# Kernel optimization log

Hardware: AMD Instinct MI355X
Metric: run time of the kernel (lower is better)

Reference implementation:

```python
"""Hybrid bidirectional encoder block: parallel GLA + Mamba-2 (SSD) branches with per-branch sigmoid merge gates, then a SwiGLU FFN.

Inputs:
  x_prompt (BATCH, SEQ, D_MODEL)
  x_sample (DEC_BATCH, DEC_SEQ, D_MODEL)
  per-layer weights stacked on a leading DEPTH axis, plus one final RMSNorm gain.
Outputs:
  (y_prompt (BATCH, SEQ, D_MODEL), y_sample (DEC_BATCH, DEC_SEQ, D_MODEL))

Per layer:
  u = RMSNorm(x)
  P = u @ W_in, one combined projection whose columns feed every head group
  GLA branch (4 heads, dk=64, dv=128):
    low-rank forget gates, one per direction
    forward (inclusive) + backward (exclusive) chunked gated linear attention
    per-head RMSNorm, then swish output gate
  SSD branch (16 heads, head dim 64, 4 B/C groups, state 64):
    centred depthwise conv on x/B/C, then SiLU
    forward (inclusive) + backward (exclusive) chunked SSD, each direction with its own dt/A
    D skip term, then gated RMSNorm with SiLU(z)
  merge: m = sig(g1) * (o_gla @ Wb1) + sig(g2) * (o_ssd @ Wb2)
  x = x + m @ W_out
  x = x + SwiGLU(RMSNorm(x))
Final RMSNorm.
"""
import math
import jax, jax.numpy as jnp
from jax import lax
import numpy as np

D_MODEL = 1024
BATCH = 4
SEQ = 4096
DEPTH = 1
DEC_BATCH = 16
DEC_SEQ = 4096

GLA_HEADS = 4
GLA_DK = 64
GLA_DV = 128
GLA_QK = GLA_HEADS * GLA_DK
GLA_V = GLA_HEADS * GLA_DV
GLA_GATE_RANK = 16
GLA_GATE_NORM = 16.0
GLA_CHUNK = 64
SSM_HEAD_DIM = 64
SSM_INNER = 1024
SSM_HEADS = SSM_INNER // SSM_HEAD_DIM
SSM_GROUPS = 4
SSM_HPG = SSM_HEADS // SSM_GROUPS
SSM_STATE = 64
SSM_CONV = 5
SSM_CHUNK = 128
SSM_XBC = SSM_INNER + 2 * SSM_GROUPS * SSM_STATE
D_FF = ((8 * D_MODEL // 3 + 255) // 256) * 256
EPS = 1e-6
IN_SIZES = (GLA_QK, GLA_QK, GLA_V, GLA_V, GLA_GATE_RANK, GLA_GATE_RANK,
            SSM_INNER, SSM_XBC, SSM_HEADS, SSM_HEADS, D_MODEL, D_MODEL)
IN_COLS = sum(IN_SIZES)


def rmsnorm(x, w):
    xf = x.astype(jnp.float32)
    xf = xf * lax.rsqrt(jnp.mean(xf * xf, axis=-1, keepdims=True) + EPS)
    return (xf * w.astype(jnp.float32)).astype(x.dtype)


def split_cols(t, sizes):
    idx = np.cumsum(np.array(sizes))[:-1].tolist()
    return jnp.split(t, idx, axis=-1)


def bidir(fn, fwd_args, bwd_args):
    """Forward scan is inclusive of the diagonal; the backward scan runs on the flipped
    sequence and is strictly exclusive, so each token is counted once."""
    rev = lambda t: jnp.flip(t, axis=1)
    return fn(*fwd_args, True) + rev(fn(*[rev(a) for a in bwd_args], False))


def gla_scan(q, k, v, log_g, inclusive):
    """Chunked gated linear attention.

    Recurrence: S_t = diag(a_t) S_{t-1} + k_t^T v_t and o_t = q_t S_t.
    Shapes: q, k, log_g are (b, L, h, dk); v is (b, L, h, dv).
    """
    b, L, h, dk = q.shape
    dv = v.shape[-1]
    Q = GLA_CHUNK
    c = L // Q
    q = q.reshape(b, c, Q, h, dk)
    k = k.reshape(b, c, Q, h, dk)
    v = v.reshape(b, c, Q, h, dv)
    g_cs = jnp.cumsum(log_g.reshape(b, c, Q, h, dk), axis=2)
    q_dec = q * jnp.exp(g_cs)
    att = jnp.einsum('bclhd,bcshd->bchls', q_dec, k * jnp.exp(-g_cs))
    mask = jnp.tril(jnp.ones((Q, Q), dtype=bool), 0 if inclusive else -1)
    att = jnp.where(mask, att, 0.0)
    o = jnp.einsum('bchls,bcshv->bclhv', att, v)
    g_end = g_cs[:, :, -1]
    states = jnp.einsum('bclhd,bclhv->bchdv', k * jnp.exp(g_end[:, :, None] - g_cs), v)

    def step(s, inp):
        dec, st = inp
        return dec[..., None] * s + st, s

    _, s_in = lax.scan(step, jnp.zeros((b, h, dk, dv), q.dtype),
                       (jnp.moveaxis(jnp.exp(g_end), 1, 0), jnp.moveaxis(states, 1, 0)))
    o = o + jnp.einsum('bclhd,cbhdv->bclhv', q_dec, s_in)
    return o.reshape(b, L, h, dv)


def ssd_scan(xh, log_a, bm, cm, inclusive):
    """Chunked Mamba-2 SSD with scalar per-head decay and grouped B/C.

    Shapes: xh is (b, L, g, j, p) and already dt-scaled; log_a is (b, L, g, j);
    bm and cm are (b, L, g, n).
    """
    b, L, g, j, p = xh.shape
    n = bm.shape[-1]
    Q = SSM_CHUNK
    c = L // Q
    xh = xh.reshape(b, c, Q, g, j, p)
    bm = bm.reshape(b, c, Q, g, n)
    cm = cm.reshape(b, c, Q, g, n)
    a_cs = jnp.cumsum(log_a.reshape(b, c, Q, g, j), axis=2)
    a_t = jnp.moveaxis(a_cs, 2, -1)
    mask = jnp.tril(jnp.ones((Q, Q), dtype=bool), 0 if inclusive else -1)
    decay = jnp.exp(jnp.where(mask, a_t[..., :, None] - a_t[..., None, :], -jnp.inf))
    cb = jnp.einsum('bclgn,bcsgn->bcgls', cm, bm)
    y = jnp.einsum('bcgls,bcgjls,bcsgjp->bclgjp', cb, decay, xh)
    a_end = a_cs[:, :, -1]
    states = jnp.einsum('bclgn,bclgj,bclgjp->bcgjpn', bm, jnp.exp(a_end[:, :, None] - a_cs), xh)

    def step(s, inp):
        dec, st = inp
        return dec[..., None, None] * s + st, s

    _, s_in = lax.scan(step, jnp.zeros((b, g, j, p, n), xh.dtype),
                       (jnp.moveaxis(jnp.exp(a_end), 1, 0), jnp.moveaxis(states, 1, 0)))
    y = y + jnp.einsum('bclgn,cbgjpn,bclgj->bclgjp', cm, s_in, jnp.exp(a_cs))
    return y.reshape(b, L, g, j, p)


def mixer(u, w_in, gla_up_f, gla_bias_f, gla_up_b, gla_bias_b, gla_norm_w, conv_w, conv_b,
          dt_bias_f, dt_bias_b, a_log_f, a_log_b, d_skip, ssm_norm_w, w_br_gla, w_br_ssm, w_out):
    b, L, _ = u.shape
    proj = (u @ w_in).astype(jnp.float32)
    q, k, v, og, rf, rb, z, xbc, dtf, dtb, gate_gla, gate_ssm = split_cols(proj, IN_SIZES)

    q = q.reshape(b, L, GLA_HEADS, GLA_DK) * (GLA_DK ** -0.5)
    k = k.reshape(b, L, GLA_HEADS, GLA_DK)
    v = v.reshape(b, L, GLA_HEADS, GLA_DV)
    lg_f = (jax.nn.log_sigmoid(rf @ gla_up_f + gla_bias_f) / GLA_GATE_NORM).reshape(b, L, GLA_HEADS, GLA_DK)
    lg_b = (jax.nn.log_sigmoid(rb @ gla_up_b + gla_bias_b) / GLA_GATE_NORM).reshape(b, L, GLA_HEADS, GLA_DK)
    lg_f = lg_f.astype(jnp.float32)
    lg_b = lg_b.astype(jnp.float32)
    o_gla = bidir(gla_scan, (q, k, v, lg_f), (q, k, v, lg_b))
    o_gla = rmsnorm(o_gla, gla_norm_w).reshape(b, L, GLA_V) * jax.nn.silu(og)

    xbc = lax.conv_general_dilated(
        xbc, conv_w[:, None, :].astype(jnp.float32),
        window_strides=(1,),
        padding=((SSM_CONV // 2, SSM_CONV // 2),),
        dimension_numbers=('NWC', 'WIO', 'NWC'),
        feature_group_count=SSM_XBC)
    xbc = jax.nn.silu(xbc + conv_b)
    xs, bm, cm = split_cols(xbc, (SSM_INNER, SSM_GROUPS * SSM_STATE, SSM_GROUPS * SSM_STATE))
    xs = xs.reshape(b, L, SSM_GROUPS, SSM_HPG, SSM_HEAD_DIM)
    bm = bm.reshape(b, L, SSM_GROUPS, SSM_STATE)
    cm = cm.reshape(b, L, SSM_GROUPS, SSM_STATE)

    def dir_inputs(dt_raw, dt_bias, a_log):
        dt = jax.nn.softplus(dt_raw + dt_bias).astype(jnp.float32).reshape(b, L, SSM_GROUPS, SSM_HPG)
        a = -jnp.exp(a_log.astype(jnp.float32)).reshape(SSM_GROUPS, SSM_HPG)
        return (xs * dt[..., None], dt * a, bm, cm)

    y = bidir(ssd_scan, dir_inputs(dtf, dt_bias_f, a_log_f), dir_inputs(dtb, dt_bias_b, a_log_b))
    y = y + d_skip.reshape(SSM_GROUPS, SSM_HPG)[:, :, None] * xs
    y = rmsnorm(y.reshape(b, L, SSM_INNER) * jax.nn.silu(z), ssm_norm_w)

    m = jax.nn.sigmoid(gate_gla) * (o_gla @ w_br_gla) + jax.nn.sigmoid(gate_ssm) * (y @ w_br_ssm)
    return (m @ w_out).astype(u.dtype)


def swiglu(u, w_gate, w_up, w_down):
    return (jax.nn.silu(u @ w_gate) * (u @ w_up)) @ w_down


def setup_inputs(seed: int = 0) -> dict:
    key = jax.random.key(seed)
    ks = iter(jax.random.split(key, 32))
    f32 = jnp.float32

    def nrm(shape, scale):
        return jax.random.normal(next(ks), shape, f32) * scale

    def gain(shape):
        return 1.0 + 0.02 * jax.random.normal(next(ks), shape, f32)

    def dt_bias(shape):
        dt = jnp.exp(jax.random.uniform(next(ks), shape, f32, math.log(1e-3), math.log(1e-1)))
        return dt + jnp.log(-jnp.expm1(-dt))

    def a_log(shape):
        return jnp.log(jax.random.uniform(next(ks), shape, f32, 1.0, 16.0))

    Dp = DEPTH
    return {
        "x_prompt": jax.random.normal(next(ks), (BATCH, SEQ, D_MODEL), f32),
        "x_sample": jax.random.normal(next(ks), (DEC_BATCH, DEC_SEQ, D_MODEL), f32),
        "norm_mix_w": gain((Dp, D_MODEL)),
        "w_in": nrm((Dp, D_MODEL, IN_COLS), D_MODEL ** -0.5),
        "gla_up_f": nrm((Dp, GLA_GATE_RANK, GLA_QK), GLA_GATE_RANK ** -0.5),
        "gla_bias_f": nrm((Dp, GLA_QK), 0.1),
        "gla_up_b": nrm((Dp, GLA_GATE_RANK, GLA_QK), GLA_GATE_RANK ** -0.5),
        "gla_bias_b": nrm((Dp, GLA_QK), 0.1),
        "gla_norm_w": gain((Dp, GLA_DV)),
        "conv_w": nrm((Dp, SSM_CONV, SSM_XBC), SSM_CONV ** -0.5),
        "conv_b": nrm((Dp, SSM_XBC), 0.02),
        "dt_bias_f": dt_bias((Dp, SSM_HEADS)),
        "dt_bias_b": dt_bias((Dp, SSM_HEADS)),
        "a_log_f": a_log((Dp, SSM_HEADS)),
        "a_log_b": a_log((Dp, SSM_HEADS)),
        "d_skip": gain((Dp, SSM_HEADS)),
        "ssm_norm_w": gain((Dp, SSM_INNER)),
        "w_br_gla": nrm((Dp, GLA_V, D_MODEL), GLA_V ** -0.5),
        "w_br_ssm": nrm((Dp, SSM_INNER, D_MODEL), SSM_INNER ** -0.5),
        "w_out": nrm((Dp, D_MODEL, D_MODEL), D_MODEL ** -0.5),
        "norm_ffn_w": gain((Dp, D_MODEL)),
        "w_ffn_gate": nrm((Dp, D_MODEL, D_FF), D_MODEL ** -0.5),
        "w_ffn_up": nrm((Dp, D_MODEL, D_FF), D_MODEL ** -0.5),
        "w_ffn_down": nrm((Dp, D_FF, D_MODEL), D_FF ** -0.5),
        "norm_final_w": gain((D_MODEL,)),
    }


def reference(x_prompt, x_sample, norm_mix_w, w_in, gla_up_f, gla_bias_f, gla_up_b, gla_bias_b,
              gla_norm_w, conv_w, conv_b, dt_bias_f, dt_bias_b, a_log_f, a_log_b, d_skip,
              ssm_norm_w, w_br_gla, w_br_ssm, w_out, norm_ffn_w, w_ffn_gate, w_ffn_up,
              w_ffn_down, norm_final_w):
    def run(x):
        for l in range(DEPTH):
            u = rmsnorm(x, norm_mix_w[l])
            x = x + mixer(u, w_in[l], gla_up_f[l], gla_bias_f[l], gla_up_b[l], gla_bias_b[l],
                          gla_norm_w[l], conv_w[l], conv_b[l], dt_bias_f[l], dt_bias_b[l],
                          a_log_f[l], a_log_b[l], d_skip[l], ssm_norm_w[l], w_br_gla[l],
                          w_br_ssm[l], w_out[l])
            x = x + swiglu(rmsnorm(x, norm_ffn_w[l]), w_ffn_gate[l], w_ffn_up[l], w_ffn_down[l]).astype(x.dtype)
        return rmsnorm(x, norm_final_w)

    y_prompt = run(x_prompt)
    y_sample = run(x_sample)
    return (y_prompt, y_sample)
```

## Files before the change

kernel.hip:

```cpp
#include <hip/hip_runtime.h>
#include <hip/hip_cooperative_groups.h>
#include <cstdio>
namespace cg = cooperative_groups;

namespace pg8 {
#define PG8_LAS __attribute__((address_space(3)))
typedef unsigned short bf16_t;
typedef short bf16x8 __attribute__((ext_vector_type(8)));
typedef float f32x4 __attribute__((ext_vector_type(4)));
typedef unsigned u32x4 __attribute__((ext_vector_type(4)));
constexpr int BM = 256, BK = 64, HALF = 128, HTB = HALF * BK * 2  , STAGE_BYTES = 8 * HTB, NXCD = 8, WGM = 8;

__host__ __device__ __forceinline__ int lds_byte(int r, int c) { const int st = (r >> 4) * 2 + (c >> 5), rr = r & 15, cc = c & 31, ob = rr * 64 + cc * 2; return st * 1024 + (ob ^ (((ob >> 9) & 1) << 5)); }
__host__ __device__ __forceinline__ void stage_rc(int b, int& R, int& C) { const int st = b / 1024, sb = b % 1024, swz = sb ^ (((sb >> 9) & 1) << 5); R = (st >> 1) * 16 + swz / 64; C = (st & 1) * 32 + (swz % 64) / 2; }
__host__ __device__ __forceinline__ int perm32(int rho) { const int n = rho >> 4, i = rho & 15; return 8 * (i >> 2) + 4 * n + (i & 3); }

struct Unit { int pm, pn; };
struct Gemm { const bf16_t* A; const bf16_t* Bt; int M, N, K; };

struct StaticOrder {
    int nM, nN, nwg, G, c;
    __host__ __device__ void init(int M, int N, int G_, int c_) { nM = M / BM; nN = N / BM; nwg = nM * nN; G = G_; c = c_; }
    __host__ __device__ bool next(int i, Unit& u) const {
        const long L = (long)i * G + c; if (L >= nwg) return false;
// ... 135 lines not shown
typedef unsigned u32x4 __attribute__((ext_vector_type(4)));
typedef unsigned u32x2 __attribute__((ext_vector_type(2)));
typedef unsigned short u16x4 __attribute__((ext_vector_type(4)));
using pg8::cvt_pk_bf16;

constexpr int DM = 1024, NTOK = 81920, MH = 49152  , NSEQH = 12, NPTOK = 16384, PC = 6208, DFF = 2816;
constexpr int PASS_ROW0[2] = {0, 49152}, PASS_ROWS[2] = {49152, 32768}, PASS_SEQ[2] = {12, 8};
constexpr int C_Q = 0, C_K = 256, C_V = 512, C_OG = 1024, C_RF = 1536, C_Z = 1568, C_XBC = 2592, C_BM = 3616, C_CM = 3872, C_DTF = 4128, C_DTB = 4144, C_G1 = 4160, C_G2 = 5184;
constexpr float EPS = 1e-6f;
constexpr int XCD_BAR_WORDS_ = 3456;

constexpr size_t WS_WIN = 0;
constexpr size_t WS_WB1 = WS_WIN + (size_t)6400 * 1024 * 2;
constexpr size_t WS_WB2 = WS_WB1 + (size_t)1024 * 512 * 2;
constexpr size_t WS_WOUT = WS_WB2 + (size_t)1024 * 1024 * 2;
constexpr size_t WS_WGU = WS_WOUT + (size_t)1024 * 1024 * 2;
constexpr size_t WS_WD = WS_WGU + (size_t)5632 * 1024 * 2;
constexpr size_t WS_RSS1 = WS_WD + (size_t)1024 * 2816 * 2;
constexpr size_t WS_RSS2 = WS_RSS1 + (size_t)NTOK * 4;
constexpr size_t WS_RSSY = WS_RSS2 + (size_t)NTOK * 4;
constexpr size_t WS_GDEC = WS_RSSY + (size_t)NTOK * 4;
constexpr size_t WS_SDEC = WS_GDEC + (size_t)NSEQH * 64 * 2 * 4 * 64 * 4;
constexpr size_t WS_PROJ = WS_SDEC + (size_t)NSEQH * 32 * 2 * 16 * 4;
constexpr size_t WS_U = WS_PROJ + (size_t)MH * PC * 2;
constexpr size_t WS_OG = WS_U;
constexpr size_t WS_Y = WS_U + (size_t)MH * 512 * 2;
constexpr size_t WS_ST = WS_U + (size_t)MH * 1536 * 2;
constexpr size_t WS_GS = WS_ST;
constexpr size_t WS_SS = WS_ST + (size_t)MH * 2048;
constexpr size_t WS_T = WS_ST;
constexpr size_t WS_MM = WS_ST + (size_t)MH * 2048;
constexpr size_t WS_X1B = WS_U;
constexpr size_t WS_BAR = WS_ST + (size_t)MH * 4096;
constexpr size_t WS_END = WS_BAR + (size_t)XCD_BAR_WORDS_ * 4;
static_assert(WS_PROJ % 256 == 0 && WS_U % 256 == 0 && WS_ST % 256 == 0 && WS_END < (size_t)1020 * 1000 * 1000, "ws map");

struct Params {
    const float* xp; const float* xs; const float* norm_mix_w; const float* w_in; const float* gla_up_f; const float* gla_bias_f; const float* gla_up_b; const float* gla_bias_b;
    const float* gla_norm_w; const float* conv_w; const float* conv_b; const float* dt_bias_f; const float* dt_bias_b; const float* a_log_f; const float* a_log_b; const float* d_skip;
    const float* ssm_norm_w; const float* w_br_gla; const float* w_br_ssm; const float* w_out; const float* norm_ffn_w; const float* w_ffn_gate; const float* w_ffn_up; const float* w_ffn_down;
    const float* norm_final_w; float* out; unsigned char* ws;
};

__device__ __forceinline__ float bf2f(unsigned short b) { return __uint_as_float(((unsigned)b) << 16); }
__device__ __forceinline__ float bflo(unsigned u) { return __uint_as_float(u << 16); }
__device__ __forceinline__ float bfhi(unsigned u) { return __uint_as_float(u & 0xffff0000u); }
__device__ __forceinline__ unsigned short f2bf(float f) { return (unsigned short)(cvt_pk_bf16(f, 0.f) & 0xffffu); }
__device__ __forceinline__ float sigmoidf_(float x) { return __builtin_amdgcn_rcpf(1.0f + __expf(-x)); }
__device__ __forceinline__ float siluf_(float x) { return x * __builtin_amdgcn_rcpf(1.0f + __expf(-x)); }
typedef float f32x2 __attribute__((ext_vector_type(2)));
__device__ __forceinline__ f32x2 sigmoid2(f32x2 x) { const f32x2 t = x * -1.4426950408889634f; f32x2 e; e.x = __builtin_amdgcn_exp2f(t.x); e.y = __builtin_amdgcn_exp2f(t.y); const f32x2 d = e + 1.0f;
    f32x2 r; r.x = __builtin_amdgcn_rcpf(d.x); r.y = __builtin_amdgcn_rcpf(d.y); return r; }
__device__ __forceinline__ f32x2 bfpair(unsigned w) { return (f32x2){bflo(w), bfhi(w)}; }
__device__ __forceinline__ float softplusf_(float x) { return fmaxf(x, 0.f) + log1pf(__expf(-fabsf(x))); }
__device__ __forceinline__ const float* xrow(const Params& p, int grow) { return grow < NPTOK ? p.xp + (size_t)grow * DM : p.xs + (size_t)(grow - NPTOK) * DM; }
__device__ __forceinline__ void unpack8(const u32x4 v, float* o) { o[0] = bflo(v.x); o[1] = bfhi(v.x); o[2] = bflo(v.y); o[3] = bfhi(v.y); o[4] = bflo(v.z); o[5] = bfhi(v.z); o[6] = bflo(v.w); o[7] = bfhi(v.w); }
__device__ __forceinline__ u32x4 pack8(const float* o) { u32x4 w; w.x = cvt_pk_bf16(o[0], o[1]); w.y = cvt_pk_bf16(o[2], o[3]); w.z = cvt_pk_bf16(o[4], o[5]); w.w = cvt_pk_bf16(o[6], o[7]); return w; }
__device__ __forceinline__ float shfl_idx(float x, int src_lane) { return __int_as_float(__builtin_amdgcn_ds_bpermute(src_lane << 2, __float_as_int(x))); }
__device__ __forceinline__ float bcast_lane63(float x) { return __int_as_float(__builtin_amdgcn_readlane(__float_as_int(x), 63)); }
template <int N> __device__ __forceinline__ float dpp_row_shr(float x) { return __int_as_float(__builtin_amdgcn_update_dpp(0, __float_as_int(x), 0x110 + N, 0xf, 0xf, true)); }
__device__ __forceinline__ float wave_incl_scan_tot(float x, int lane, float& tot) {
    x += dpp_row_shr<1>(x); x += dpp_row_shr<2>(x); x += dpp_row_shr<4>(x); x += dpp_row_shr<8>(x);
    const float t0 = __int_as_float(__builtin_amdgcn_readlane(__float_as_int(x), 15)), t1 = __int_as_float(__builtin_amdgcn_readlane(__float_as_int(x), 31));
    const float t2 = __int_as_float(__builtin_amdgcn_readlane(__float_as_int(x), 47)), t3 = __int_as_float(__builtin_amdgcn_readlane(__float_as_int(x), 63));
    const int row = lane >> 4;
    const float add = (row >= 1 ? t0 : 0.f) + (row >= 2 ? t1 : 0.f) + (row >= 3 ? t2 : 0.f);
    tot = (t0 + t1) + (t2 + t3);
    return x + add;
}
__device__ __forceinline__ bf16x8 frag_row(const LAS unsigned char* base, int RS, int row0, int k0, int lane) {
    return *(const LAS bf16x8*)(base + (row0 + (lane & 15)) * RS + (k0 + 8 * (lane >> 4)) * 2);
}
__device__ __forceinline__ bf16x8 frag_tr(unsigned base_addr, int RS, int k0, int c0, int lane) {
    const int g = lane >> 4, q = (lane & 15) >> 2, pp = lane & 3;
    const unsigned a0 = base_addr + (unsigned)((k0 + 8 * g + q) * RS + (c0 + 4 * pp) * 2), a1 = a0 + 4u * (unsigned)RS;
    u16x4 lo, hi;
    asm volatile("ds_read_b64_tr_b16 %0, %2\n\tds_read_b64_tr_b16 %1, %3\n\ts_waitcnt lgkmcnt(0)" : "=&v"(lo), "=&v"(hi) : "v"(a0), "v"(a1) : "memory");
    bf16x8 r; r[0] = (short)lo[0]; r[1] = (short)lo[1]; r[2] = (short)lo[2]; r[3] = (short)lo[3]; r[4] = (short)hi[0]; r[5] = (short)hi[1]; r[6] = (short)hi[2]; r[7] = (short)hi[3];
    return r;
}
#define MFMA16(a, b, c) __builtin_amdgcn_mfma_f32_16x16x32_bf16(a, b, c, 0, 0, 0)
__device__ __forceinline__ void frag_tr4(bf16x8 (&r)[4], unsigned base_addr, int RS, int k0, int c0, int cstep, int lane) {
    const int g = lane >> 4, q = (lane & 15) >> 2, pp = lane & 3;
    const unsigned a0 = base_addr + (unsigned)((k0 + 8 * g + q) * RS + (c0 + 4 * pp) * 2), a1 = a0 + 4u * (unsigned)RS; const unsigned cs = (unsigned)cstep * 2u;
    u16x4 lo[4], hi[4];
#pragma unroll
// ... 73 lines not shown
    __syncthreads();
}

struct EpiProj {
    static constexpr bool PERM = true, AFTER_DRAIN = false;
    bf16_t* O;
    __device__ __forceinline__ void operator()(const f32x4 (&acc)[2][2][4][2], const pg8::Unit& u, int wr, int wc, int fr, int fq) const {
        const int row0 = u.pm * 256 + wr * 64 + fr, col0 = u.pn * 256 + wc * 32 + 8 * fq;
#pragma unroll
        for (int ai = 0; ai < 2; ++ai)
#pragma unroll
            for (int m = 0; m < 4; ++m) { bf16_t* rowp = O + (size_t)(row0 + ai * 128 + m * 16) * PC;
#pragma unroll
                for (int bj = 0; bj < 2; ++bj) { const int c = col0 + bj * 128; const f32x4 v0 = acc[ai][bj][m][0], v1 = acc[ai][bj][m][1];
                    u32x4 w; w.x = cvt_pk_bf16(v0[0], v0[1]); w.y = cvt_pk_bf16(v0[2], v0[3]); w.z = cvt_pk_bf16(v1[0], v1[1]); w.w = cvt_pk_bf16(v1[2], v1[3]);
                    if (c < PC) *(u32x4*)(rowp + c) = w; } }
    }
};
struct EpiM1 {
    static constexpr bool PERM = true, AFTER_DRAIN = false;
    const bf16_t* proj; bf16_t* T;
    __device__ __forceinline__ void operator()(const f32x4 (&acc)[2][2][4][2], const pg8::Unit& u, int wr, int wc, int fr, int fq) const {
        const int row0 = u.pm * 256 + wr * 64 + fr, col0 = u.pn * 256 + wc * 32 + 8 * fq;
#pragma unroll
        for (int ai = 0; ai < 2; ++ai) {
            u32x4 gq[4][2];
#pragma unroll
            for (int m = 0; m < 4; ++m)
#pragma unroll
                for (int bj = 0; bj < 2; ++bj) gq[m][bj] = *(const u32x4*)(proj + (size_t)(row0 + ai * 128 + m * 16) * PC + C_G1 + col0 + bj * 128);
#pragma unroll
            for (int m = 0; m < 4; ++m) { const int row = row0 + ai * 128 + m * 16;
#pragma unroll
                for (int bj = 0; bj < 2; ++bj) { const int c = col0 + bj * 128; const u32x4 gw = gq[m][bj]; const f32x4 a0 = acc[ai][bj][m][0], a1 = acc[ai][bj][m][1];
                    const f32x2 o0 = sigmoid2(bfpair(gw.x)) * (f32x2){a0[0], a0[1]}, o1 = sigmoid2(bfpair(gw.y)) * (f32x2){a0[2], a0[3]}, o2 = sigmoid2(bfpair(gw.z)) * (f32x2){a1[0], a1[1]}, o3 = sigmoid2(bfpair(gw.w)) * (f32x2){a1[2], a1[3]};
                    u32x4 w; w.x = cvt_pk_bf16(o0.x, o0.y); w.y = cvt_pk_bf16(o1.x, o1.y); w.z = cvt_pk_bf16(o2.x, o2.y); w.w = cvt_pk_bf16(o3.x, o3.y);
                    *(u32x4*)(T + (size_t)row * DM + c) = w; } }
        }
    }
};
struct EpiM2 {
    static constexpr bool PERM = true, AFTER_DRAIN = false;
    const bf16_t* proj; const bf16_t* T; bf16_t* MMo; const float* rssy;
    __device__ __forceinline__ void operator()(const f32x4 (&acc)[2][2][4][2], const pg8::Unit& u, int wr, int wc, int fr, int fq) const {
        const int row0 = u.pm * 256 + wr * 64 + fr, col0 = u.pn * 256 + wc * 32 + 8 * fq;
#pragma unroll
        for (int ai = 0; ai < 2; ++ai)
#pragma unroll
            for (int mh = 0; mh < 2; ++mh) {
                u32x4 gq[2][2], tq[2][2]; float rsv[2];
#pragma unroll
                for (int mm = 0; mm < 2; ++mm) { const int row = row0 + ai * 128 + (2 * mh + mm) * 16; rsv[mm] = rssy[row];
#pragma unroll
                    for (int bj = 0; bj < 2; ++bj) { const int c = col0 + bj * 128; gq[mm][bj] = *(const u32x4*)(proj + (size_t)row * PC + C_G2 + c); tq[mm][bj] = *(const u32x4*)(T + (size_t)row * DM + c); } }
#pragma unroll
                for (int mm = 0; mm < 2; ++mm) { const int m = 2 * mh + mm, row = row0 + ai * 128 + m * 16; const float rs = rsqrtf(rsv[mm] * (1.0f / 1024.0f) + EPS);
#pragma unroll
                    for (int bj = 0; bj < 2; ++bj) { const int c = col0 + bj * 128; const u32x4 gw = gq[mm][bj], tw = tq[mm][bj]; const f32x4 a0 = acc[ai][bj][m][0] * rs, a1 = acc[ai][bj][m][1] * rs;
                        const f32x2 o0 = sigmoid2(bfpair(gw.x)) * (f32x2){a0[0], a0[1]} + bfpair(tw.x), o1 = sigmoid2(bfpair(gw.y)) * (f32x2){a0[2], a0[3]} + bfpair(tw.y),
                                    o2 = sigmoid2(bfpair(gw.z)) * (f32x2){a1[0], a1[1]} + bfpair(tw.z), o3 = sigmoid2(bfpair(gw.w)) * (f32x2){a1[2], a1[3]} + bfpair(tw.w);
                        u32x4 w; w.x = cvt_pk_bf16(o0.x, o0.y); w.y = cvt_pk_bf16(o1.x, o1.y); w.z = cvt_pk_bf16(o2.x, o2.y); w.w = cvt_pk_bf16(o3.x, o3.y);
                        *(u32x4*)(MMo + (size_t)row * DM + c) = w; } }
            }
    }
};
struct EpiOut {
    static constexpr bool PERM = true, AFTER_DRAIN = false;
    Params p; int grow0; bf16_t* X1B; float* rss;
    __device__ __forceinline__ void operator()(const f32x4 (&acc)[2][2][4][2], const pg8::Unit& u, int wr, int wc, int fr, int fq) const {
        const int row0 = u.pm * 256 + wr * 64 + fr, col0 = u.pn * 256 + wc * 32 + 8 * fq, ln_ = fq * 16 + fr;
#pragma unroll
        for (int ai = 0; ai < 2; ++ai)
#pragma unroll
            for (int mh = 0; mh < 2; ++mh) {
                f32x4 xa[2][2][2];
#pragma unroll
                for (int mm = 0; mm < 2; ++mm) { const float* xr = xrow(p, grow0 + row0 + ai * 128 + (2 * mh + mm) * 16);
#pragma unroll
                    for (int bj = 0; bj < 2; ++bj) { xa[mm][bj][0] = *(const f32x4*)(xr + col0 + bj * 128); xa[mm][bj][1] = *(const f32x4*)(xr + col0 + bj * 128 + 4); } }
#pragma unroll
                for (int mm = 0; mm < 2; ++mm) { const int m = 2 * mh + mm, row = row0 + ai * 128 + m * 16, grow = grow0 + row; float* orow = p.out + (size_t)grow * DM; float ss = 0.f;
#pragma unroll
                    for (int bj = 0; bj < 2; ++bj) { const int c = col0 + bj * 128;
                        const f32x4 a = xa[mm][bj][0] + acc[ai][bj][m][0], b = xa[mm][bj][1] + acc[ai][bj][m][1];
                        *(f32x4*)(orow + c) = a; *(f32x4*)(orow + c + 4) = b;
                        ss += a[0] * a[0] + a[1] * a[1] + a[2] * a[2] + a[3] * a[3] + b[0] * b[0] + b[1] * b[1] + b[2] * b[2] + b[3] * b[3];
                        u32x4 w; w.x = cvt_pk_bf16(a[0], a[1]); w.y = cvt_pk_bf16(a[2], a[3]); w.z = cvt_pk_bf16(b[0], b[1]); w.w = cvt_pk_bf16(b[2], b[3]);
                        *(u32x4*)(X1B + (size_t)row * DM + c) = w; }
                    ss += shfl_idx(ss, ln_ ^ 16); ss += shfl_idx(ss, ln_ ^ 32);
                    if (fq == 0) atomicAdd(rss + grow, ss); }
            }
    }
};
struct EpiSwi {
    static constexpr bool PERM = true, AFTER_DRAIN = false;
    const float* rss; bf16_t* H;
    __device__ __forceinline__ void operator()(const f32x4 (&acc)[2][2][4][2], const pg8::Unit& u, int wr, int wc, int fr, int fq) const {
        const int row0 = u.pm * 256 + wr * 64 + fr, hc = u.pn * 128 + wc * 32 + 8 * fq;
        float rsv[2][4];
#pragma unroll
        for (int ai = 0; ai < 2; ++ai)
#pragma unroll
            for (int m = 0; m < 4; ++m) rsv[ai][m] = rss[row0 + ai * 128 + m * 16];
#pragma unroll
        for (int ai = 0; ai < 2; ++ai)
#pragma unroll
            for (int m = 0; m < 4; ++m) { const int row = row0 + ai * 128 + m * 16; const float rs = rsqrtf(rsv[ai][m] * (1.0f / 1024.0f) + EPS); u32x4 w;
#pragma unroll
                for (int n = 0; n < 2; ++n) { const f32x4 g4 = acc[ai][0][m][n] * rs, u4 = acc[ai][1][m][n] * rs;
                    const f32x2 ga = {g4[0], g4[1]}, gb = {g4[2], g4[3]}, ua = {u4[0], u4[1]}, ub = {u4[2], u4[3]};
                    const f32x2 ha = (ga * sigmoid2(ga)) * ua, hb = (gb * sigmoid2(gb)) * ub;
                    if (n == 0) { w.x = cvt_pk_bf16(ha.x, ha.y); w.y = cvt_pk_bf16(hb.x, hb.y); } else { w.z = cvt_pk_bf16(ha.x, ha.y); w.w = cvt_pk_bf16(hb.x, hb.y); } }
                *(u32x4*)(H + (size_t)row * DFF + hc) = w; }
    }
};
struct EpiDown {
    static constexpr bool PERM = true, AFTER_DRAIN = false;
    float* out; int grow0; float* rss;
    __device__ __forceinline__ void operator()(const f32x4 (&acc)[2][2][4][2], const pg8::Unit& u, int wr, int wc, int fr, int fq) const {
        const int row0 = u.pm * 256 + wr * 64 + fr, col0 = u.pn * 256 + wc * 32 + 8 * fq, ln_ = fq * 16 + fr;
#pragma unroll
        for (int ai = 0; ai < 2; ++ai)
#pragma unroll
            for (int mh = 0; mh < 2; ++mh) {
                f32x4 xa[2][2][2];
#pragma unroll
                for (int mm = 0; mm < 2; ++mm) { const float* xr = out + (size_t)(grow0 + row0 + ai * 128 + (2 * mh + mm) * 16) * DM;
#pragma unroll
                    for (int bj = 0; bj < 2; ++bj) { xa[mm][bj][0] = *(const f32x4*)(xr + col0 + bj * 128); xa[mm][bj][1] = *(const f32x4*)(xr + col0 + bj * 128 + 4); } }
#pragma unroll
                for (int mm = 0; mm < 2; ++mm) { const int m = 2 * mh + mm, grow = grow0 + row0 + ai * 128 + m * 16; float* orow = out + (size_t)grow * DM; float ss = 0.f;
#pragma unroll
                    for (int bj = 0; bj < 2; ++bj) { const int c = col0 + bj * 128;
                        const f32x4 a = xa[mm][bj][0] + acc[ai][bj][m][0], b = xa[mm][bj][1] + acc[ai][bj][m][1];
                        *(f32x4*)(orow + c) = a; *(f32x4*)(orow + c + 4) = b;
                        ss += a[0] * a[0] + a[1] * a[1] + a[2] * a[2] + a[3] * a[3] + b[0] * b[0] + b[1] * b[1] + b[2] * b[2] + b[3] * b[3]; }
                    ss += shfl_idx(ss, ln_ ^ 16); ss += shfl_idx(ss, ln_ ^ 32);
                    if (fq == 0) atomicAdd(rss + grow, ss); }
            }
    }
};

__device__ __forceinline__ void transpose_tile(const float* src, int N, int k0, int n0, bf16_t* dst, int K, int mode, const float* kscale, LAS float* tl, int tid) {
    for (int i = tid; i < 1024; i += 512) { const int kk = i >> 4, n4 = (i & 15) * 4; f32x4 v = *(const f32x4*)(src + (size_t)(k0 + kk) * N + n0 + n4); if (kscale) v *= kscale[k0 + kk];
        tl[kk * 65 + n4] = v[0]; tl[kk * 65 + n4 + 1] = v[1]; tl[kk * 65 + n4 + 2] = v[2]; tl[kk * 65 + n4 + 3] = v[3]; }
    __syncthreads();
// ... 20 lines not shown
    for (int i = gt; i < 3 * NTOK; i += GT) rs[i] = 0.f;
}
__device__ __forceinline__ void phase_u(const Params& p, int row0, int nrows, int tid) {
    const int wave = tid >> 6, lane = tid & 63; bf16_t* U = (bf16_t*)(p.ws + WS_U);
    const int RST = gridDim.x * 8;
    for (int rb = blockIdx.x * 8 + wave; rb < nrows; rb += 2 * RST) {
        f32x4 v[2][4]; float ss[2] = {0.f, 0.f};
#pragma unroll
        for (int q = 0; q < 2; ++q) { const int r = rb + q * RST; if (r < nrows) { const float* xr = xrow(p, row0 + r);
#pragma unroll
            for (int i = 0; i < 4; ++i) v[q][i] = ((const f32x4*)xr)[lane + 64 * i]; } else {
#pragma unroll
            for (int i = 0; i < 4; ++i) v[q][i] = (f32x4){0.f, 0.f, 0.f, 0.f}; } }
        f32x4 wv[4];
#pragma unroll
        for (int i = 0; i < 4; ++i) wv[i] = ((const f32x4*)p.norm_mix_w)[lane + 64 * i];
#pragma unroll
        for (int q = 0; q < 2; ++q) {
#pragma unroll
            for (int i = 0; i < 4; ++i) ss[q] += v[q][i][0] * v[q][i][0] + v[q][i][1] * v[q][i][1] + v[q][i][2] * v[q][i][2] + v[q][i][3] * v[q][i][3];
#pragma unroll
            for (int o = 1; o < 64; o <<= 1) ss[q] += shfl_idx(ss[q], lane ^ o);
            const float rstd = rsqrtf(ss[q] * (1.0f / 1024.0f) + EPS); const int r = rb + q * RST;
            if (r < nrows) {
#pragma unroll
                for (int i = 0; i < 4; ++i) { u32x2 o; o.x = cvt_pk_bf16(v[q][i][0] * rstd * wv[i][0], v[q][i][1] * rstd * wv[i][1]); o.y = cvt_pk_bf16(v[q][i][2] * rstd * wv[i][2], v[q][i][3] * rstd * wv[i][3]);
                    *(u32x2*)(U + (size_t)r * DM + 4 * (lane + 64 * i)) = o; } }
        }
    }
}

constexpr int G_QF = 0, G_KF = 9216, G_QB = 18432, G_KB = 27648, G_V = 36864, G_ATT = 54272, G_SFT = 63488, G_SBT = 81920, G_SSQ = 100352, G_RS = 144, G_RSV = 272,
              G_UP = 101376, G_BIAS = 109568, G_KR = 110080, G_QR = 119296, G_RFB = 128512, G_RSR = 80, G_OGR = 133632, G_STG3 = 110080, G_STG1 = 63488, G_GNW = 151040;
struct GlaPF { u32x4 k, q, rf; f32x4 up, bias, gnw; };
template <bool S3>
__device__ __forceinline__ void gla_pf_load(GlaPF& f, const Params& p, int item, int tid) {
    const int h = item & 3, c = (item >> 2) & 63, seq = item >> 8, r0 = seq * 4096 + c * 64;
    const bf16_t* proj = (const bf16_t*)(p.ws + WS_PROJ);
    { const int row = tid >> 3, ch = tid & 7; const bf16_t* pr = proj + (size_t)(r0 + row) * PC; f.k = *(const u32x4*)(pr + C_K + 64 * h + ch * 8); if (S3) f.q = *(const u32x4*)(pr + C_Q + 64 * h + ch * 8); }
    if (tid < 256) { const int row = tid >> 2, ch = tid & 3; f.rf = *(const u32x4*)(proj + (size_t)(r0 + row) * PC + C_RF + ch * 8); }
    { const int dr = tid >> 8, r = (tid >> 4) & 15, d4 = tid & 15; f.up = *(const f32x4*)((dr ? p.gla_up_b : p.gla_up_f) + r * 256 + 64 * h + 4 * d4); }
    if (tid < 32) f.bias = *(const f32x4*)(((tid >> 4) ? p.gla_bias_b : p.gla_bias_f) + 64 * h + 4 * (tid & 15));
    if (S3 && tid >= 64 && tid < 96) f.gnw = *(const f32x4*)(p.gla_norm_w + 4 * (tid - 64));
}
template <bool S3>
__device__ __forceinline__ void gla_pf_store(const GlaPF& f, LAS unsigned char* l, int tid) {
    { const int row = tid >> 3, ch = tid & 7; *(LAS u32x4*)(l + G_KR + row * G_RS + ch * 16) = f.k; if (S3) *(LAS u32x4*)(l + G_QR + row * G_RS + ch * 16) = f.q; }
    if (tid < 256) { const int row = tid >> 2, ch = tid & 3; *(LAS u32x4*)(l + G_RFB + row * G_RSR + ch * 16) = f.rf; }
    *(LAS f32x4*)(l + G_UP + tid * 16) = f.up;
    if (tid < 32) *(LAS f32x4*)(l + G_BIAS + tid * 16) = f.bias;
    if (S3 && tid >= 64 && tid < 96) *(LAS f32x4*)(l + G_GNW + (tid - 64) * 16) = f.gnw;
}
#define LBAR() do { asm volatile("s_waitcnt lgkmcnt(0)" ::: "memory"); __builtin_amdgcn_s_barrier(); asm volatile("" ::: "memory"); } while (0)
template <bool S3>
__device__ __forceinline__ void gla_prep(LAS unsigned char* l, int lane, int w, int h, float* gdec_out) {
    const int dir = w >> 2, dq = w & 3;
    float rv[16];
    { const LAS unsigned char* rp = l + G_RFB + lane * G_RSR + 32 * dir; unpack8(*(const LAS u32x4*)rp, rv); unpack8(*(const LAS u32x4*)(rp + 16), rv + 8); }
    const LAS float* UPL = (const LAS float*)(l + G_UP) + dir * 1024; const LAS float* BIASL = (const LAS float*)(l + G_BIAS) + dir * 64;
#pragma unroll
    for (int grp = 0; grp < 4; ++grp) {
        float lgv[4];
#pragma unroll
        for (int q = 0; q < 4; ++q) {
            const int d = 16 * dq + 4 * grp + q;
            float z = BIASL[d];
#pragma unroll
            for (int r = 0; r < 16; ++r) z += rv[r] * UPL[r * 64 + d];
            lgv[q] = -(fmaxf(-z, 0.f) + __logf(1.0f + __expf(-fabsf(z)))) * 0.0625f;
        }
        __builtin_amdgcn_sched_barrier(0);
        const u32x2 kraw = *(const LAS u32x2*)(l + G_KR + lane * G_RS + 32 * dq + 8 * grp);
        const float kv[4] = {bflo(kraw.x), bfhi(kraw.x), bflo(kraw.y), bfhi(kraw.y)};
        float qv[4] = {0.f, 0.f, 0.f, 0.f};
        if (S3) { const u32x2 qraw = *(const LAS u32x2*)(l + G_QR + lane * G_RS + 32 * dq + 8 * grp); qv[0] = bflo(qraw.x); qv[1] = bfhi(qraw.x); qv[2] = bflo(qraw.y); qv[3] = bfhi(qraw.y); }
        float qd[4], kd[4];
#pragma unroll
        for (int q = 0; q < 4; ++q) {
            const int d = 16 * dq + 4 * grp + q;
            const float lg = lgv[q];
            float tot;
            const float incl = wave_incl_scan_tot(lg, lane, tot);
            const float G = dir ? (tot - incl + lg) : incl;
            if (!S3) {
                const float kp = kv[q] * __expf(tot - G);
                *(LAS bf16_t*)(l + G_QF + (dir * 64 + d) * G_RS + lane * 2) = f2bf(kp);
                if (lane == 0) gdec_out[dir * 256 + h * 64 + d] = __expf(tot);
            } else {
                qd[q] = qv[q] * 0.125f * __expf(G); kd[q] = kv[q] * __expf(-G);
            }
        }
        if (S3) {
            u32x2 qo, ko; qo.x = cvt_pk_bf16(qd[0], qd[1]); qo.y = cvt_pk_bf16(qd[2], qd[3]); ko.x = cvt_pk_bf16(kd[0], kd[1]); ko.y = cvt_pk_bf16(kd[2], kd[3]);
            *(LAS u32x2*)(l + (dir ? G_QB : G_QF) + lane * G_RS + 32 * dq + 8 * grp) = qo;
            *(LAS u32x2*)(l + (dir ? G_KB : G_KF) + lane * G_RS + 32 * dq + 8 * grp) = ko;
        }
        __builtin_amdgcn_sched_barrier(0);
    }
}
__device__ __forceinline__ void gla_s1_item(const Params& p, int item, int next_item, GlaPF& pf, LAS unsigned char* l, unsigned lbase, int tid) {
    const int lane = tid & 63, w = __builtin_amdgcn_readfirstlane(tid >> 6);
    const int h = item & 3, c = (item >> 2) & 63, seq = item >> 8, r0 = seq * 4096 + c * 64;
    const bf16_t* proj = (const bf16_t*)(p.ws + WS_PROJ);
    float* gdec = (float*)(p.ws + WS_GDEC) + (size_t)((seq * 64 + c) * 2) * 256;
    gla_pf_store<false>(pf, l, tid);
    u32x4 vr[2];
#pragma unroll
    for (int k = 0; k < 2; ++k) { const int i = tid + 512 * k, row = i >> 4, ch = i & 15; vr[k] = *(const u32x4*)(proj + (size_t)(r0 + row) * PC + C_V + 128 * h + ch * 8); }
    LBAR();
    gla_prep<false>(l, lane, w, h, gdec);
#pragma unroll
    for (int k = 0; k < 2; ++k) { const int i = tid + 512 * k, row = i >> 4, ch = i & 15; *(LAS u32x4*)(l + G_V + row * G_RSV + ch * 16) = vr[k]; }
    if (next_item >= 0) gla_pf_load<false>(pf, p, next_item, tid);
    LBAR();
    const int dir = w >> 2, dvb0 = (w & 3) * 2, g = lane >> 4, ln = lane & 15;
    LAS unsigned char* stg = l + G_STG1 + w * 4608;
#pragma unroll
    for (int i = 0; i < 2; ++i) {
        bf16x8 A[2];
#pragma unroll
        for (int ks = 0; ks < 2; ++ks) A[ks] = frag_tr(lbase + G_V, G_RSV, 32 * ks, 16 * (dvb0 + i), lane);
#pragma unroll
        for (int n = 0; n < 4; ++n) { f32x4 acc = {0.f, 0.f, 0.f, 0.f};
#pragma unroll
            for (int ks = 0; ks < 2; ++ks) acc = MFMA16(A[ks], frag_row(l + G_QF + dir * 64 * G_RS, G_RS, 16 * n, 32 * ks, lane), acc);
#pragma unroll
            for (int r = 0; r < 4; ++r) *(LAS bf16_t*)(stg + (16 * i + 4 * g + r) * G_RS + (16 * n + ln) * 2) = f2bf(acc[r]); }
    }
    asm volatile("" ::: "memory");
    bf16_t* GS = (bf16_t*)(p.ws + WS_GS) + ((size_t)(((seq * 64 + c) * 2 + dir) * 4 + h)) * 8192 + (size_t)dvb0 * 16 * 64;
#pragma unroll
    for (int k = 0; k < 4; ++k) { const int i = lane + 64 * k, row = i >> 3, ch = i & 7; *(u32x4*)(GS + row * 64 + ch * 8) = *(const LAS u32x4*)(stg + row * G_RS + ch * 16); }
    LBAR();
}
__device__ __forceinline__ void gla_s3_item(const Params& p, int item, int next_item, GlaPF& pf, LAS unsigned char* l, unsigned lbase, int tid) {
    const int lane = tid & 63, w = __builtin_amdgcn_readfirstlane(tid >> 6);
    const int h = item & 3, c = (item >> 2) & 63, seq = item >> 8, r0 = seq * 4096 + c * 64;
    const bf16_t* proj = (const bf16_t*)(p.ws + WS_PROJ);
    gla_pf_store<true>(pf, l, tid);
    u32x4 vr[2], ogr[2], str[4];
    const bf16_t* GSb = (const bf16_t*)(p.ws + WS_GS);
#pragma unroll
    for (int k = 0; k < 2; ++k) { const int i = tid + 512 * k, row = i >> 4, ch = i & 15; const bf16_t* pr = proj + (size_t)(r0 + row) * PC;
        vr[k] = *(const u32x4*)(pr + C_V + 128 * h + ch * 8); ogr[k] = *(const u32x4*)(pr + C_OG + 128 * h + ch * 8); }
#pragma unroll
    for (int k = 0; k < 4; ++k) { const int i = tid + 512 * k, dir = i >> 10, row = (i >> 3) & 127, ch = i & 7;
        str[k] = *(const u32x4*)(GSb + ((size_t)(((seq * 64 + c) * 2 + dir) * 4 + h)) * 8192 + row * 64 + ch * 8); }
    const int g = lane >> 4, ln = lane & 15, tb = w >> 1, dvh = w & 1;
    LBAR();
    gla_prep<true>(l, lane, w, h, nullptr);
#pragma unroll
    for (int k = 0; k < 2; ++k) { const int i = tid + 512 * k, row = i >> 4, ch = i & 15; *(LAS u32x4*)(l + G_V + row * G_RSV + ch * 16) = vr[k]; *(LAS u32x4*)(l + G_OGR + row * G_RSV + ch * 16) = ogr[k]; }
#pragma unroll
    for (int k = 0; k < 4; ++k) { const int i = tid + 512 * k, dir = i >> 10, row = (i >> 3) & 127, ch = i & 7; *(LAS u32x4*)(l + (dir ? G_SBT : G_SFT) + row * G_RS + ch * 16) = str[k]; }
    if (next_item >= 0) gla_pf_load<true>(pf, p, next_item, tid);
    LBAR();
    {
        const int ti = w >> 1;
#pragma unroll
        for (int k = 0; k < 2; ++k) { const int si = 2 * (w & 1) + k; f32x4 af = {0.f, 0.f, 0.f, 0.f}, ab = {0.f, 0.f, 0.f, 0.f};
            if (ti >= si) {
#pragma unroll
                for (int ks = 0; ks < 2; ++ks) af = MFMA16(frag_row(l + G_QF, G_RS, 16 * ti, 32 * ks, lane), frag_row(l + G_KF, G_RS, 16 * si, 32 * ks, lane), af); }
            if (ti <= si) {
#pragma unroll
                for (int ks = 0; ks < 2; ++ks) ab = MFMA16(frag_row(l + G_QB, G_RS, 16 * ti, 32 * ks, lane), frag_row(l + G_KB, G_RS, 16 * si, 32 * ks, lane), ab); }
#pragma unroll
            for (int r = 0; r < 4; ++r) { const int t = 16 * ti + 4 * g + r, s = 16 * si + ln; *(LAS bf16_t*)(l + G_ATT + t * G_RS + s * 2) = f2bf(s <= t ? af[r] : ab[r]); }
        }
    }
    LBAR();
    f32x4 acc[4];
#pragma unroll
    for (int i = 0; i < 4; ++i) acc[i] = (f32x4){0.f, 0.f, 0.f, 0.f};
#pragma unroll
    for (int ks = 0; ks < 2; ++ks) {
        const bf16x8 a_att = frag_row(l + G_ATT, G_RS, 16 * tb, 32 * ks, lane), a_qf = frag_row(l + G_QF, G_RS, 16 * tb, 32 * ks, lane), a_qb = frag_row(l + G_QB, G_RS, 16 * tb, 32 * ks, lane);
        bf16x8 vb[4]; frag_tr4(vb, lbase + G_V, G_RSV, 32 * ks, 64 * dvh, 16, lane);
#pragma unroll
        for (int i = 0; i < 4; ++i) { const int dvb = dvh * 4 + i;
            acc[i] = MFMA16(a_att, vb[i], acc[i]);
            acc[i] = MFMA16(a_qf, frag_row(l + G_SFT, G_RS, 16 * dvb, 32 * ks, lane), acc[i]);
            acc[i] = MFMA16(a_qb, frag_row(l + G_SBT, G_RS, 16 * dvb, 32 * ks, lane), acc[i]); }
// ... 349 lines not shown
```

Baseline: 4.205 ms.

## Cache GLA log-decay gates from stage 1 in workspace and reload in stage 3

Stage 1 of the GLA branch now writes the computed low-rank forget-gate log values (fp16) to a new workspace region. Stage 3 prefetches them instead of reloading the low-rank factors, up-projection and bias and recomputing the softplus. The stage-1 gate computation is also vectorised over four columns, and the sigmoid epilogues revert from paired f32x2 helpers to a scalar per-element loop. This trades stage-3 ALU work and small loads for extra global writes and reads, adds fp16 rounding of the gates, and enlarges the workspace.

```diff
diff --git a/kernel.hip b/kernel.hip
--- a/kernel.hip
+++ b/kernel.hip
@@ -191,8 +191,9 @@
 constexpr size_t WS_MM = WS_ST + (size_t)MH * 2048;
 constexpr size_t WS_X1B = WS_U;
 constexpr size_t WS_BAR = WS_ST + (size_t)MH * 4096;
-constexpr size_t WS_END = WS_BAR + (size_t)XCD_BAR_WORDS_ * 4;
-static_assert(WS_PROJ % 256 == 0 && WS_U % 256 == 0 && WS_ST % 256 == 0 && WS_END < (size_t)1020 * 1000 * 1000, "ws map");
+constexpr size_t WS_LG = WS_BAR + 16384;
+constexpr size_t WS_END = WS_LG + (size_t)NSEQH * 256 * 8192 * 2;
+static_assert(WS_PROJ % 256 == 0 && WS_U % 256 == 0 && WS_ST % 256 == 0 && WS_END < (size_t)1070 * 1000 * 1000, "ws map");
 
 struct Params {
     const float* xp; const float* xs; const float* norm_mix_w; const float* w_in; const float* gla_up_f; const float* gla_bias_f; const float* gla_up_b; const float* gla_bias_b;
@@ -207,10 +208,6 @@
 __device__ __forceinline__ unsigned short f2bf(float f) { return (unsigned short)(cvt_pk_bf16(f, 0.f) & 0xffffu); }
 __device__ __forceinline__ float sigmoidf_(float x) { return __builtin_amdgcn_rcpf(1.0f + __expf(-x)); }
 __device__ __forceinline__ float siluf_(float x) { return x * __builtin_amdgcn_rcpf(1.0f + __expf(-x)); }
-typedef float f32x2 __attribute__((ext_vector_type(2)));
-__device__ __forceinline__ f32x2 sigmoid2(f32x2 x) { const f32x2 t = x * -1.4426950408889634f; f32x2 e; e.x = __builtin_amdgcn_exp2f(t.x); e.y = __builtin_amdgcn_exp2f(t.y); const f32x2 d = e + 1.0f;
-    f32x2 r; r.x = __builtin_amdgcn_rcpf(d.x); r.y = __builtin_amdgcn_rcpf(d.y); return r; }
-__device__ __forceinline__ f32x2 bfpair(unsigned w) { return (f32x2){bflo(w), bfhi(w)}; }
 __device__ __forceinline__ float softplusf_(float x) { return fmaxf(x, 0.f) + log1pf(__expf(-fabsf(x))); }
 __device__ __forceinline__ const float* xrow(const Params& p, int grow) { return grow < NPTOK ? p.xp + (size_t)grow * DM : p.xs + (size_t)(grow - NPTOK) * DM; }
 __device__ __forceinline__ void unpack8(const u32x4 v, float* o) { o[0] = bflo(v.x); o[1] = bfhi(v.x); o[2] = bflo(v.y); o[3] = bfhi(v.y); o[4] = bflo(v.z); o[5] = bfhi(v.z); o[6] = bflo(v.w); o[7] = bfhi(v.w); }
@@ -350,10 +347,11 @@
 #pragma unroll
             for (int m = 0; m < 4; ++m) { const int row = row0 + ai * 128 + m * 16;
 #pragma unroll
-                for (int bj = 0; bj < 2; ++bj) { const int c = col0 + bj * 128; const u32x4 gw = gq[m][bj]; const f32x4 a0 = acc[ai][bj][m][0], a1 = acc[ai][bj][m][1];
-                    const f32x2 o0 = sigmoid2(bfpair(gw.x)) * (f32x2){a0[0], a0[1]}, o1 = sigmoid2(bfpair(gw.y)) * (f32x2){a0[2], a0[3]}, o2 = sigmoid2(bfpair(gw.z)) * (f32x2){a1[0], a1[1]}, o3 = sigmoid2(bfpair(gw.w)) * (f32x2){a1[2], a1[3]};
-                    u32x4 w; w.x = cvt_pk_bf16(o0.x, o0.y); w.y = cvt_pk_bf16(o1.x, o1.y); w.z = cvt_pk_bf16(o2.x, o2.y); w.w = cvt_pk_bf16(o3.x, o3.y);
-                    *(u32x4*)(T + (size_t)row * DM + c) = w; } }
+                for (int bj = 0; bj < 2; ++bj) { const int c = col0 + bj * 128; float gv[8], o[8];
+                    unpack8(gq[m][bj], gv);
+#pragma unroll
+                    for (int j = 0; j < 8; ++j) o[j] = sigmoidf_(gv[j]) * acc[ai][bj][m][j >> 2][j & 3];
+                    *(u32x4*)(T + (size_t)row * DM + c) = pack8(o); } }
         }
     }
 };
@@ -374,11 +372,11 @@
 #pragma unroll
                 for (int mm = 0; mm < 2; ++mm) { const int m = 2 * mh + mm, row = row0 + ai * 128 + m * 16; const float rs = rsqrtf(rsv[mm] * (1.0f / 1024.0f) + EPS);
 #pragma unroll
-                    for (int bj = 0; bj < 2; ++bj) { const int c = col0 + bj * 128; const u32x4 gw = gq[mm][bj], tw = tq[mm][bj]; const f32x4 a0 = acc[ai][bj][m][0] * rs, a1 = acc[ai][bj][m][1] * rs;
-                        const f32x2 o0 = sigmoid2(bfpair(gw.x)) * (f32x2){a0[0], a0[1]} + bfpair(tw.x), o1 = sigmoid2(bfpair(gw.y)) * (f32x2){a0[2], a0[3]} + bfpair(tw.y),
-                                    o2 = sigmoid2(bfpair(gw.z)) * (f32x2){a1[0], a1[1]} + bfpair(tw.z), o3 = sigmoid2(bfpair(gw.w)) * (f32x2){a1[2], a1[3]} + bfpair(tw.w);
-                        u32x4 w; w.x = cvt_pk_bf16(o0.x, o0.y); w.y = cvt_pk_bf16(o1.x, o1.y); w.z = cvt_pk_bf16(o2.x, o2.y); w.w = cvt_pk_bf16(o3.x, o3.y);
-                        *(u32x4*)(MMo + (size_t)row * DM + c) = w; } }
+                    for (int bj = 0; bj < 2; ++bj) { const int c = col0 + bj * 128; float gv[8], tv[8], o[8];
+                        unpack8(gq[mm][bj], gv); unpack8(tq[mm][bj], tv);
+#pragma unroll
+                        for (int j = 0; j < 8; ++j) o[j] = tv[j] + sigmoidf_(gv[j]) * rs * acc[ai][bj][m][j >> 2][j & 3];
+                        *(u32x4*)(MMo + (size_t)row * DM + c) = pack8(o); } }
             }
     }
 };
@@ -423,13 +421,10 @@
 #pragma unroll
         for (int ai = 0; ai < 2; ++ai)
 #pragma unroll
-            for (int m = 0; m < 4; ++m) { const int row = row0 + ai * 128 + m * 16; const float rs = rsqrtf(rsv[ai][m] * (1.0f / 1024.0f) + EPS); u32x4 w;
-#pragma unroll
-                for (int n = 0; n < 2; ++n) { const f32x4 g4 = acc[ai][0][m][n] * rs, u4 = acc[ai][1][m][n] * rs;
-                    const f32x2 ga = {g4[0], g4[1]}, gb = {g4[2], g4[3]}, ua = {u4[0], u4[1]}, ub = {u4[2], u4[3]};
-                    const f32x2 ha = (ga * sigmoid2(ga)) * ua, hb = (gb * sigmoid2(gb)) * ub;
-                    if (n == 0) { w.x = cvt_pk_bf16(ha.x, ha.y); w.y = cvt_pk_bf16(hb.x, hb.y); } else { w.z = cvt_pk_bf16(ha.x, ha.y); w.w = cvt_pk_bf16(hb.x, hb.y); } }
-                *(u32x4*)(H + (size_t)row * DFF + hc) = w; }
+            for (int m = 0; m < 4; ++m) { const int row = row0 + ai * 128 + m * 16; const float rs = rsqrtf(rsv[ai][m] * (1.0f / 1024.0f) + EPS); float o[8];
+#pragma unroll
+                for (int j = 0; j < 8; ++j) { const float gt = rs * acc[ai][0][m][j >> 2][j & 3], up = rs * acc[ai][1][m][j >> 2][j & 3]; o[j] = siluf_(gt) * up; }
+                *(u32x4*)(H + (size_t)row * DFF + hc) = pack8(o); }
     }
 };
 struct EpiDown {
@@ -516,42 +511,52 @@
 
 constexpr int G_QF = 0, G_KF = 9216, G_QB = 18432, G_KB = 27648, G_V = 36864, G_ATT = 54272, G_SFT = 63488, G_SBT = 81920, G_SSQ = 100352, G_RS = 144, G_RSV = 272,
               G_UP = 101376, G_BIAS = 109568, G_KR = 110080, G_QR = 119296, G_RFB = 128512, G_RSR = 80, G_OGR = 133632, G_STG3 = 110080, G_STG1 = 63488, G_GNW = 151040;
-struct GlaPF { u32x4 k, q, rf; f32x4 up, bias, gnw; };
+struct GlaPF { u32x4 k, q, rf; f32x4 up, bias, gnw; unsigned short lg[16]; };
 template <bool S3>
 __device__ __forceinline__ void gla_pf_load(GlaPF& f, const Params& p, int item, int tid) {
     const int h = item & 3, c = (item >> 2) & 63, seq = item >> 8, r0 = seq * 4096 + c * 64;
     const bf16_t* proj = (const bf16_t*)(p.ws + WS_PROJ);
     { const int row = tid >> 3, ch = tid & 7; const bf16_t* pr = proj + (size_t)(r0 + row) * PC; f.k = *(const u32x4*)(pr + C_K + 64 * h + ch * 8); if (S3) f.q = *(const u32x4*)(pr + C_Q + 64 * h + ch * 8); }
-    if (tid < 256) { const int row = tid >> 2, ch = tid & 3; f.rf = *(const u32x4*)(proj + (size_t)(r0 + row) * PC + C_RF + ch * 8); }
-    { const int dr = tid >> 8, r = (tid >> 4) & 15, d4 = tid & 15; f.up = *(const f32x4*)((dr ? p.gla_up_b : p.gla_up_f) + r * 256 + 64 * h + 4 * d4); }
-    if (tid < 32) f.bias = *(const f32x4*)(((tid >> 4) ? p.gla_bias_b : p.gla_bias_f) + 64 * h + 4 * (tid & 15));
-    if (S3 && tid >= 64 && tid < 96) f.gnw = *(const f32x4*)(p.gla_norm_w + 4 * (tid - 64));
+    if (!S3) {
+        if (tid < 256) { const int row = tid >> 2, ch = tid & 3; f.rf = *(const u32x4*)(proj + (size_t)(r0 + row) * PC + C_RF + ch * 8); }
+        { const int dr = tid >> 8, r = (tid >> 4) & 15, d4 = tid & 15; f.up = *(const f32x4*)((dr ? p.gla_up_b : p.gla_up_f) + r * 256 + 64 * h + 4 * d4); }
+        if (tid < 32) f.bias = *(const f32x4*)(((tid >> 4) ? p.gla_bias_b : p.gla_bias_f) + 64 * h + 4 * (tid & 15));
+    } else {
+        if (tid >= 64 && tid < 96) f.gnw = *(const f32x4*)(p.gla_norm_w + 4 * (tid - 64));
+        const unsigned short* lgp = (const unsigned short*)(p.ws + WS_LG) + (size_t)item * 8192 + (size_t)((tid >> 8) * 64 + ((tid >> 6) & 3) * 16) * 64 + (tid & 63);
+#pragma unroll
+        for (int dd = 0; dd < 16; ++dd) f.lg[dd] = lgp[dd * 64];
+    }
 }
 template <bool S3>
 __device__ __forceinline__ void gla_pf_store(const GlaPF& f, LAS unsigned char* l, int tid) {
     { const int row = tid >> 3, ch = tid & 7; *(LAS u32x4*)(l + G_KR + row * G_RS + ch * 16) = f.k; if (S3) *(LAS u32x4*)(l + G_QR + row * G_RS + ch * 16) = f.q; }
-    if (tid < 256) { const int row = tid >> 2, ch = tid & 3; *(LAS u32x4*)(l + G_RFB + row * G_RSR + ch * 16) = f.rf; }
-    *(LAS f32x4*)(l + G_UP + tid * 16) = f.up;
-    if (tid < 32) *(LAS f32x4*)(l + G_BIAS + tid * 16) = f.bias;
-    if (S3 && tid >= 64 && tid < 96) *(LAS f32x4*)(l + G_GNW + (tid - 64) * 16) = f.gnw;
+    if (!S3) {
+        if (tid < 256) { const int row = tid >> 2, ch = tid & 3; *(LAS u32x4*)(l + G_RFB + row * G_RSR + ch * 16) = f.rf; }
+        *(LAS f32x4*)(l + G_UP + tid * 16) = f.up;
+        if (tid < 32) *(LAS f32x4*)(l + G_BIAS + tid * 16) = f.bias;
+    } else if (tid >= 64 && tid < 96) *(LAS f32x4*)(l + G_GNW + (tid - 64) * 16) = f.gnw;
 }
 #define LBAR() do { asm volatile("s_waitcnt lgkmcnt(0)" ::: "memory"); __builtin_amdgcn_s_barrier(); asm volatile("" ::: "memory"); } while (0)
 template <bool S3>
-__device__ __forceinline__ void gla_prep(LAS unsigned char* l, int lane, int w, int h, float* gdec_out) {
+__device__ __forceinline__ void gla_prep(LAS unsigned char* l, int lane, int w, int h, float* gdec_out, const GlaPF& pf, unsigned short* lgbuf) {
     const int dir = w >> 2, dq = w & 3;
     float rv[16];
-    { const LAS unsigned char* rp = l + G_RFB + lane * G_RSR + 32 * dir; unpack8(*(const LAS u32x4*)rp, rv); unpack8(*(const LAS u32x4*)(rp + 16), rv + 8); }
+    if (!S3) { const LAS unsigned char* rp = l + G_RFB + lane * G_RSR + 32 * dir; unpack8(*(const LAS u32x4*)rp, rv); unpack8(*(const LAS u32x4*)(rp + 16), rv + 8); }
     const LAS float* UPL = (const LAS float*)(l + G_UP) + dir * 1024; const LAS float* BIASL = (const LAS float*)(l + G_BIAS) + dir * 64;
 #pragma unroll
     for (int grp = 0; grp < 4; ++grp) {
         float lgv[4];
-#pragma unroll
-        for (int q = 0; q < 4; ++q) {
-            const int d = 16 * dq + 4 * grp + q;
-            float z = BIASL[d];
-#pragma unroll
-            for (int r = 0; r < 16; ++r) z += rv[r] * UPL[r * 64 + d];
-            lgv[q] = -(fmaxf(-z, 0.f) + __logf(1.0f + __expf(-fabsf(z)))) * 0.0625f;
+        if (!S3) {
+            f32x4 z4 = *(const LAS f32x4*)(BIASL + 16 * dq + 4 * grp);
+#pragma unroll
+            for (int r = 0; r < 16; ++r) z4 += rv[r] * *(const LAS f32x4*)(UPL + r * 64 + 16 * dq + 4 * grp);
+#pragma unroll
+            for (int q = 0; q < 4; ++q) { lgv[q] = -(fmaxf(-z4[q], 0.f) + __logf(1.0f + __expf(-fabsf(z4[q])))) * 0.0625f;
+                lgbuf[(size_t)(dir * 64 + 16 * dq + 4 * grp + q) * 64 + lane] = __builtin_bit_cast(unsigned short, (_Float16)lgv[q]); }
+        } else {
+#pragma unroll
+            for (int q = 0; q < 4; ++q) lgv[q] = (float)__builtin_bit_cast(_Float16, pf.lg[4 * grp + q]);
         }
         __builtin_amdgcn_sched_barrier(0);
         const u32x2 kraw = *(const LAS u32x2*)(l + G_KR + lane * G_RS + 32 * dq + 8 * grp);
@@ -592,7 +597,7 @@
 #pragma unroll
     for (int k = 0; k < 2; ++k) { const int i = tid + 512 * k, row = i >> 4, ch = i & 15; vr[k] = *(const u32x4*)(proj + (size_t)(r0 + row) * PC + C_V + 128 * h + ch * 8); }
     LBAR();
-    gla_prep<false>(l, lane, w, h, gdec);
+    gla_prep<false>(l, lane, w, h, gdec, pf, (unsigned short*)(p.ws + WS_LG) + (size_t)item * 8192);
 #pragma unroll
     for (int k = 0; k < 2; ++k) { const int i = tid + 512 * k, row = i >> 4, ch = i & 15; *(LAS u32x4*)(l + G_V + row * G_RSV + ch * 16) = vr[k]; }
     if (next_item >= 0) gla_pf_load<false>(pf, p, next_item, tid);
@@ -632,7 +637,7 @@
         str[k] = *(const u32x4*)(GSb + ((size_t)(((seq * 64 + c) * 2 + dir) * 4 + h)) * 8192 + row * 64 + ch * 8); }
     const int g = lane >> 4, ln = lane & 15, tb = w >> 1, dvh = w & 1;
     LBAR();
-    gla_prep<true>(l, lane, w, h, nullptr);
+    gla_prep<true>(l, lane, w, h, nullptr, pf, nullptr);
 #pragma unroll
     for (int k = 0; k < 2; ++k) { const int i = tid + 512 * k, row = i >> 4, ch = i & 15; *(LAS u32x4*)(l + G_V + row * G_RSV + ch * 16) = vr[k]; *(LAS u32x4*)(l + G_OGR + row * G_RSV + ch * 16) = ogr[k]; }
 #pragma unroll
```

Measured after the change: 4.198 ms (median of 2 runs). About the same (-0.2%).
